# Performance work log

Measured on AMD Instinct MI355X. Metric: run time of the kernel, lower is better.

## Reference

```python
"""Two-layer hybrid decoder trunk (YOCO-style dual path).

Layer 0 (mixer A): S5-style complex-diagonal state-space layer, widened with a SiLU gate path.
Shared K/V: one RMSNorm + K/V projection of the residual stream after the last A layer.
Layer 1 (mixer B): differential attention (Diff-Transformer) that attends to the shared K/V,
with its own query / gate projections, widened with a SiLU gate path.
Every layer: sandwich RMSNorm with adaLN shift/scale (pre) and gate (post), conditioned on c.

Inputs: x (BATCH, SEQ, D_MODEL) float32, c (BATCH, D_MODEL) float32, plus parameters.
Output: (BATCH, SEQ, D_MODEL).
"""
import math
import jax, jax.numpy as jnp
from jax import lax

D_MODEL = 1024
BATCH = 8
SEQ = 4096
DEPTH = 2

N_A_LAYERS = DEPTH // 2
N_B_LAYERS = DEPTH - N_A_LAYERS
SSM_WIDTH = D_MODEL
SSM_GROUP = 16
SSM_GROUPS = SSM_WIDTH // SSM_GROUP
SSM_STATE = 64
DT_MIN = 1e-3
DT_MAX = 1e-1
N_HEADS = 8
HEAD_DIM = D_MODEL // (2 * N_HEADS)
V_DIM = 2 * HEAD_DIM
QK_WIDTH = N_HEADS * 2 * HEAD_DIM
ATTN_WIDTH = N_HEADS * V_DIM
Q_BLOCK = 128
EPS = 1e-6


def rmsnorm(x, g):
    xf = x.astype(jnp.float32)
    y = xf * lax.rsqrt(jnp.mean(xf * xf, axis=-1, keepdims=True) + EPS)
    return (y * g.astype(jnp.float32)).astype(x.dtype)


def adaln(c, w, b):
    mod = jax.nn.silu(c) @ w + b
    shift, scale, gate = jnp.split(mod, 3, axis=-1)
    return shift[:, None, :], scale[:, None, :], gate[:, None, :]


def _linear_recurrence_op(left, right):
    a_l, b_l = left
    a_r, b_r = right
    return a_l * a_r, a_r * b_l + b_r


def s5_mixer(h, w_in, lam_re, lam_im, log_dt, b_re, b_im, c_re, c_im, d_skip, w_glu, b_glu, w_out):
    bsz, seq, _ = h.shape
    u, z = jnp.split(h @ w_in, 2, axis=-1)
    uf = u.astype(jnp.float32).reshape(bsz, seq, SSM_GROUPS, SSM_GROUP)
    lam = lax.complex(lam_re.astype(jnp.float32), lam_im.astype(jnp.float32))
    dt = jnp.exp(log_dt.astype(jnp.float32))[:, None]
    lam_bar = jnp.exp(lam * dt)
    b_mat = lax.complex(b_re.astype(jnp.float32), b_im.astype(jnp.float32))
    b_bar = ((lam_bar - 1.0) / lam)[..., None] * b_mat
    bu = jnp.einsum('blgc,gpc->blgp', uf.astype(jnp.complex64), b_bar)
    a_seq = jnp.broadcast_to(lam_bar, bu.shape)
    _, states = lax.associative_scan(_linear_recurrence_op, (a_seq, bu), axis=1)
    c_mat = lax.complex(c_re.astype(jnp.float32), c_im.astype(jnp.float32))
    y = jnp.einsum('blgp,gcp->blgc', states, c_mat).real
    y = y + d_skip.astype(jnp.float32).reshape(SSM_GROUPS, SSM_GROUP) * uf
    y = jax.nn.gelu(y.reshape(bsz, seq, SSM_WIDTH))
    y = y * jax.nn.sigmoid(y @ w_glu.astype(jnp.float32) + b_glu.astype(jnp.float32))
    y = y * jax.nn.silu(z.astype(jnp.float32))
    return y.astype(h.dtype) @ w_out


def diff_attention(h, k, v, w_in, lq1, lk1, lq2, lk2, g_sub, w_out, lambda_init):
    bsz, seq, _ = h.shape
    q, z = jnp.split(h @ w_in, [QK_WIDTH], axis=-1)
    q = q.astype(jnp.float32).reshape(bsz, seq, N_HEADS, 2, HEAD_DIM)
    lam = (jnp.exp(jnp.sum(lq1.astype(jnp.float32) * lk1.astype(jnp.float32)))
           - jnp.exp(jnp.sum(lq2.astype(jnp.float32) * lk2.astype(jnp.float32))) + lambda_init)
    n_blocks = seq // Q_BLOCK
    qb = q.reshape(bsz, n_blocks, Q_BLOCK, N_HEADS, 2, HEAD_DIM).transpose(1, 0, 2, 3, 4, 5)
    kf = k.astype(jnp.float32)
    vf = v.astype(jnp.float32)
    key_pos = jnp.arange(seq)
    scale = HEAD_DIM ** -0.5

    def block(args):
        q_blk, blk = args
        s = jnp.einsum('bqhcd,bkhcd->bhcqk', q_blk, kf) * scale
        q_pos = blk * Q_BLOCK + jnp.arange(Q_BLOCK)
        mask = key_pos[None, :] <= q_pos[:, None]
        s = jnp.where(mask, s, -jnp.inf)
        p = jax.nn.softmax(s, axis=-1)
        att = p[:, :, 0] - lam * p[:, :, 1]
        return jnp.einsum('bhqk,bkhe->bqhe', att, vf)

    o = lax.map(block, (qb, jnp.arange(n_blocks)))
    o = o.transpose(1, 0, 2, 3, 4).reshape(bsz, seq, N_HEADS, V_DIM)
    o = rmsnorm(o, g_sub) * (1.0 - lambda_init)
    o = o.reshape(bsz, seq, ATTN_WIDTH) * jax.nn.silu(z.astype(jnp.float32))
    return o.astype(h.dtype) @ w_out


def setup_inputs(seed: int = 0) -> dict:
    key = jax.random.key(seed)
    ks = jax.random.split(key, 32)
    D = D_MODEL
    nrm = lambda k, shape, s: jax.random.normal(k, shape, jnp.float32) * s
    lam_im_base = jnp.pi * jnp.arange(SSM_STATE, dtype=jnp.float32)
    return {
        "x": nrm(ks[0], (BATCH, SEQ, D), 1.0),
        "c": nrm(ks[1], (BATCH, D), 1.0),
        "ada_w": nrm(ks[2], (DEPTH, D, 3 * D), D ** -0.5),
        "ada_b": nrm(ks[3], (DEPTH, 3 * D), 0.02),
        "g_pre": 1.0 + nrm(ks[4], (DEPTH, D), 0.02),
        "g_post": 1.0 + nrm(ks[5], (DEPTH, D), 0.02),
        "a_w_in": nrm(ks[6], (N_A_LAYERS, D, 2 * SSM_WIDTH), D ** -0.5),
        "a_lam_re": -0.5 + nrm(ks[7], (N_A_LAYERS, SSM_GROUPS, SSM_STATE), 0.01),
        "a_lam_im": lam_im_base + nrm(ks[8], (N_A_LAYERS, SSM_GROUPS, SSM_STATE), 0.01),
        "a_log_dt": jax.random.uniform(ks[9], (N_A_LAYERS, SSM_GROUPS), jnp.float32,
                                       math.log(DT_MIN), math.log(DT_MAX)),
        "a_b_re": nrm(ks[10], (N_A_LAYERS, SSM_GROUPS, SSM_STATE, SSM_GROUP), (2 * SSM_GROUP) ** -0.5),
        "a_b_im": nrm(ks[11], (N_A_LAYERS, SSM_GROUPS, SSM_STATE, SSM_GROUP), (2 * SSM_GROUP) ** -0.5),
        "a_c_re": nrm(ks[12], (N_A_LAYERS, SSM_GROUPS, SSM_GROUP, SSM_STATE), (2 * SSM_STATE) ** -0.5),
        "a_c_im": nrm(ks[13], (N_A_LAYERS, SSM_GROUPS, SSM_GROUP, SSM_STATE), (2 * SSM_STATE) ** -0.5),
        "a_d": nrm(ks[14], (N_A_LAYERS, SSM_WIDTH), 1.0),
        "a_w_glu": nrm(ks[15], (N_A_LAYERS, SSM_WIDTH, SSM_WIDTH), SSM_WIDTH ** -0.5),
        "a_b_glu": nrm(ks[16], (N_A_LAYERS, SSM_WIDTH), 0.02),
        "a_w_out": nrm(ks[17], (N_A_LAYERS, SSM_WIDTH, D), SSM_WIDTH ** -0.5),
        "g_kv": 1.0 + nrm(ks[18], (D,), 0.02),
        "w_k": nrm(ks[19], (D, QK_WIDTH), D ** -0.5),
        "w_v": nrm(ks[20], (D, ATTN_WIDTH), D ** -0.5),
        "b_w_in": nrm(ks[21], (N_B_LAYERS, D, QK_WIDTH + ATTN_WIDTH), D ** -0.5),
        "b_lq1": nrm(ks[22], (N_B_LAYERS, HEAD_DIM), 0.1),
        "b_lk1": nrm(ks[23], (N_B_LAYERS, HEAD_DIM), 0.1),
        "b_lq2": nrm(ks[24], (N_B_LAYERS, HEAD_DIM), 0.1),
        "b_lk2": nrm(ks[25], (N_B_LAYERS, HEAD_DIM), 0.1),
        "b_g_sub": 1.0 + nrm(ks[26], (N_B_LAYERS, V_DIM), 0.02),
        "b_w_out": nrm(ks[27], (N_B_LAYERS, ATTN_WIDTH, D), ATTN_WIDTH ** -0.5),
    }


def reference(x, c, ada_w, ada_b, g_pre, g_post, a_w_in, a_lam_re, a_lam_im, a_log_dt,
              a_b_re, a_b_im, a_c_re, a_c_im, a_d, a_w_glu, a_b_glu, a_w_out,
              g_kv, w_k, w_v, b_w_in, b_lq1, b_lk1, b_lq2, b_lk2, b_g_sub, b_w_out):
    bsz, seq, _ = x.shape
    h = x
    k = None
    v = None
    for layer in range(DEPTH):
        shift, scale, gate = adaln(c, ada_w[layer], ada_b[layer])
        h_in = rmsnorm(h, g_pre[layer]) * (1.0 + scale) + shift
        if layer < N_A_LAYERS:
            i = layer
            y = s5_mixer(h_in, a_w_in[i], a_lam_re[i], a_lam_im[i], a_log_dt[i], a_b_re[i], a_b_im[i],
                         a_c_re[i], a_c_im[i], a_d[i], a_w_glu[i], a_b_glu[i], a_w_out[i])
        else:
            if layer == N_A_LAYERS:
                kv_in = rmsnorm(h, g_kv)
                k = (kv_in @ w_k).reshape(bsz, seq, N_HEADS, 2, HEAD_DIM)
                v = (kv_in @ w_v).reshape(bsz, seq, N_HEADS, V_DIM)
            j = layer - N_A_LAYERS
            lambda_init = 0.8 - 0.6 * math.exp(-0.3 * layer)
            y = diff_attention(h_in, k, v, b_w_in[j], b_lq1[j], b_lk1[j], b_lq2[j], b_lk2[j],
                               b_g_sub[j], b_w_out[j], lambda_init)
        h = h + gate * rmsnorm(y, g_post[layer])
    return h
```

## Files before the change

### kernel.hip

```cpp
#include <hip/hip_runtime.h>
#include <cstdio>
#include <cstdint>
#include <cmath>
#define FASTMASK 0x3fff
#define ONE_LAUNCH 1
typedef unsigned short bf16_t;
constexpr int NB = 8, SEQL = 4096, DM = 1024, MTOK = NB * SEQL;
constexpr int NGRP = 64, NTILE = MTOK / 16;
constexpr int US_P = 384, YG_P = 256;
constexpr float LAMBDA_INIT = 0.35550907f;
constexpr float ONE_M_LI = 1.0f - LAMBDA_INIT;
constexpr float RMS_EPS = 1e-6f;
constexpr float QC2 = 0.125f * 1.4426950408889634f;

__device__ __forceinline__ float bf2f(bf16_t v) { return __uint_as_float((unsigned)v << 16); }
__device__ __forceinline__ unsigned f2bf_u(float f) { unsigned u = __float_as_uint(f); return (u + 0x7fffu + ((u >> 16) & 1u)) >> 16; }
__device__ __forceinline__ bf16_t f2bf(float f) { return (bf16_t)f2bf_u(f); }
__device__ __forceinline__ unsigned pk2bf(float lo, float hi) { return f2bf_u(lo) | (f2bf_u(hi) << 16); }
__device__ __forceinline__ float silu_f(float v) { return v / (1.0f + __expf(-v)); }
__device__ __forceinline__ float sigmoid_f(float v) { return 1.0f / (1.0f + __expf(-v)); }
__device__ __forceinline__ float gelu_tanh_f(float v) {
    const float u = 0.7978845608028654f * (v + 0.044715f * v * v * v);
    const float e = __expf(2.0f * u);
    const float t = 1.0f - 2.0f / (e + 1.0f);
    return 0.5f * v * (1.0f + t);
}
__device__ __forceinline__ float wave_sum_f(float v) {
#pragma unroll
    for (int o = 1; o < 64; o <<= 1) v += __shfl_xor(v, o);
    return v;
}
__device__ __forceinline__ float wave_max_f(float v) {
#pragma unroll
    for (int o = 1; o < 64; o <<= 1) v = fmaxf(v, __shfl_xor(v, o));
    return v;
}
__device__ __forceinline__ size_t us_off(int g, int tile, int col) { return ((size_t)g * NTILE + tile) * US_P + col; }
__device__ __forceinline__ size_t yg_off(int g, int tile, int col) { return ((size_t)g * NTILE + tile) * YG_P + col; }
// ... 216 lines not shown
    const int gwv = blockIdx.x * 4 + w;
    const int h = gwv & 7, m = gwv >> 3, b = m / SEQL, qi = m % SEQL;
    qs[w][lane] = bf2f(Q[(size_t)m * DM + h * 128 + lane]); qs[w][64 + lane] = bf2f(Q[(size_t)m * DM + h * 128 + 64 + lane]);
    __syncthreads();
    float m0 = -1e30f, m1 = -1e30f, l0 = 0.f, l1 = 0.f, a00 = 0.f, a01 = 0.f, a10 = 0.f, a11 = 0.f;
    const size_t rb = (size_t)b * SEQL;
    for (int kc = 0; kc * 64 <= qi; ++kc) {
        const int key = kc * 64 + lane; const bool valid = key <= qi;
        float s0 = 0.f, s1 = 0.f;
        { const bf16_t* kr = K + (rb + (valid ? key : qi)) * DM + h * 128;
#pragma unroll
          for (int ch = 0; ch < 8; ++ch) { const u32x4_t w0 = *(const u32x4_t*)(kr + ch * 8), w1 = *(const u32x4_t*)(kr + 64 + ch * 8);
#pragma unroll
            for (int i = 0; i < 4; ++i) { s0 += qs[w][ch * 8 + 2 * i] * __uint_as_float(w0[i] << 16) + qs[w][ch * 8 + 2 * i + 1] * __uint_as_float(w0[i] & 0xffff0000u);
                                          s1 += qs[w][64 + ch * 8 + 2 * i] * __uint_as_float(w1[i] << 16) + qs[w][64 + ch * 8 + 2 * i + 1] * __uint_as_float(w1[i] & 0xffff0000u); } } }
        if (!valid) { s0 = -1e30f; s1 = -1e30f; }
        const float nm0 = fmaxf(m0, wave_max_f(s0)), nm1 = fmaxf(m1, wave_max_f(s1));
        const float f0 = exp2f(m0 - nm0), f1 = exp2f(m1 - nm1);
        const float p0 = valid ? exp2f(s0 - nm0) : 0.f, p1 = valid ? exp2f(s1 - nm1) : 0.f;
        l0 = l0 * f0 + wave_sum_f(p0); l1 = l1 * f1 + wave_sum_f(p1); m0 = nm0; m1 = nm1;
        a00 *= f0; a01 *= f0; a10 *= f1; a11 *= f1;
        const int nk = min(64, qi - kc * 64 + 1);
        for (int j = 0; j < nk; ++j) {
            const float pj0 = __shfl(p0, j), pj1 = __shfl(p1, j);
            const bf16_t* vr = V + (rb + kc * 64 + j) * DM + h * 128;
            const float v0 = bf2f(vr[lane]), v1 = bf2f(vr[64 + lane]);
            a00 += pj0 * v0; a01 += pj0 * v1; a10 += pj1 * v0; a11 += pj1 * v1;
        }
    }
    const float i0 = 1.0f / l0, i1 = 1.0f / l1;
    O0[(size_t)m * DM + h * 128 + lane] = f2bf(a00 * i0); O0[(size_t)m * DM + h * 128 + 64 + lane] = f2bf(a01 * i0);
    O1[(size_t)m * DM + h * 128 + lane] = f2bf(a10 * i1); O1[(size_t)m * DM + h * 128 + 64 + lane] = f2bf(a11 * i1);
}
namespace pg8 {
#define PG8_LAS __attribute__((address_space(3)))
typedef short bf16x8 __attribute__((ext_vector_type(8)));
typedef float f32x4 __attribute__((ext_vector_type(4)));
typedef unsigned u32x4 __attribute__((ext_vector_type(4)));
constexpr int BM = 256, BK = 64, HALF = 128, HTB = HALF * BK * 2  , STAGE_BYTES = 8 * HTB, NXCD = 8, WGM = 8;

__host__ __device__ __forceinline__ int lds_byte(int r, int c) { const int st = (r >> 4) * 2 + (c >> 5), rr = r & 15, cc = c & 31, ob = rr * 64 + cc * 2; return st * 1024 + (ob ^ (((ob >> 9) & 1) << 5)); }
__host__ __device__ __forceinline__ void stage_rc(int b, int& R, int& C) { const int st = b / 1024, sb = b % 1024, swz = sb ^ (((sb >> 9) & 1) << 5); R = (st >> 1) * 16 + swz / 64; C = (st & 1) * 32 + (swz % 64) / 2; }
__host__ __device__ __forceinline__ int perm32(int rho) { const int n = rho >> 4, i = rho & 15; return 8 * (i >> 2) + 4 * n + (i & 3); }

struct Unit { int pm, pn, grp; };
struct Gemm {
    const char* A; const char* Bt; int nt, pad0;
    unsigned a_rs, a_c16; size_t a_kstep, a_tstep, a_gstep;
    unsigned b_rs, pad1; size_t b_tstep, b_gstep;
    __device__ __forceinline__ const char* abase(const Unit& u) const { return A + (size_t)u.grp * a_gstep + (size_t)u.pm * a_tstep; }
    __device__ __forceinline__ const char* bbase(const Unit& u) const { return Bt + (size_t)u.grp * b_gstep + (size_t)u.pn * b_tstep; }
};
__device__ __forceinline__ Gemm gemm_std(const void* A, int lda, const void* Bt, int ldb, int K) {
    Gemm g; g.A = (const char*)A; g.Bt = (const char*)Bt; g.nt = K / BK; g.pad0 = 0; g.a_rs = (unsigned)lda * 2u; g.a_c16 = 32u; g.a_kstep = BK * 2; g.a_tstep = (size_t)BM * lda * 2; g.a_gstep = 0;
    g.b_rs = (unsigned)ldb * 2u; g.pad1 = 0; g.b_tstep = (size_t)BM * ldb * 2; g.b_gstep = 0; return g;
}

struct Order {
    int nM, nN, nG, nwg, G, c, only;
    __device__ __forceinline__ void init(int nM_, int nN_, int nG_, int G_, int c_) { nM = nM_; nN = nN_; nG = nG_; nwg = nM * nN * nG; G = G_; c = c_; only = -1; }
    __device__ __forceinline__ bool next(int i, Unit& u) const {
        if (only >= 0) { if (i > 0) return false; i = only; }
        const long L = (long)i * G + c; if (L >= nwg) return false;
        int wgid = (int)L; { const int q = nwg / NXCD, r = nwg % NXCD, xcd = wgid % NXCD, off = wgid / NXCD; wgid = (xcd < r ? xcd * (q + 1) : r * (q + 1) + (xcd - r) * q) + off; }
        if (nG == 1) {
            const int nig = WGM * nN, gid = wgid / nig, fm = gid * WGM, gsz = (nM - fm) < WGM ? (nM - fm) : WGM;
// ... 326 lines not shown
  #undef GAPB
  #undef EX
  #undef VRD
  #undef KRD
  #undef STEP
  #undef ENDW
  { auto rr = __builtin_amdgcn_permlane32_swap(__float_as_uint(l_reg), __float_as_uint(l_reg), false, false); l_reg = __uint_as_float(rr[0]) + __uint_as_float(rr[1]); }
  if (hi == 0) wsf[32 + r32] = l_reg; asm volatile("s_waitcnt lgkmcnt(0)" ::: "memory");
  float rli[16];
  #pragma unroll
  for (int r = 0; r < 16; ++r) rli[r] = __builtin_amdgcn_rcpf(wsf[32 + crow(r, hi)]);
  bf16* Ow = O + (rowbase + q0 + wid * QBLK) * DMA + hv * D;
  { bf16* stg = (bf16*)(shm + LDS_OST) + wid * 2048;
    #pragma unroll
    for (int r = 0; r < 16; ++r) { const int orow = crow(r, hi);
      #pragma unroll
      for (int d0 = 0; d0 < 2; ++d0) stg[orow * 64 + d0 * 32 + r32] = f2bf(o[d0][r] * rli[r]); }
    asm volatile("s_waitcnt lgkmcnt(0)" ::: "memory");
    #pragma unroll
    for (int i = 0; i < 4; ++i) { const int row = i * 8 + (lane >> 3), ch = lane & 7; const u32x4 v = *(const u32x4*)(stg + row * 64 + ch * 8); ATTN_STORE16(Ow + (long)row * DMA + ch * 8, v); } }
  asm volatile("s_waitcnt lgkmcnt(0)\n\ts_barrier" ::: "memory");
  #undef DMA_K
  #undef DMA_V
  #undef CMASK
  #undef START
  #undef RESC
  #undef ROT
}
constexpr int ATTN_LDS_BYTES = LDS_BYTES;
#undef SBAR
#undef WAIT_BAR
}

constexpr int NWAVES = 8;
constexpr size_t MiB = 1u << 20;
constexpr size_t WS_CTL = 0, CTL_ZERO_BYTES = 1 * MiB;
constexpr size_t WS_MOD = 256 * 1024;
constexpr size_t WS_LAM = 1 * MiB;
constexpr size_t WS_LB16 = 1 * MiB + 4096;
constexpr size_t WS_WIN0 = 2 * MiB, WS_WGLU = 6 * MiB, WS_WOUT0 = 8 * MiB, WS_WKV = 10 * MiB, WS_WIN1 = 14 * MiB, WS_WOUT1 = 18 * MiB;
constexpr size_t WS_BTA = 20 * MiB;
constexpr size_t WS_BTB = 28 * MiB;
constexpr size_t WS_S0 = 48 * MiB, WS_S1 = 112 * MiB, WS_S2 = 176 * MiB, WS_S3 = 240 * MiB, WS_S4 = 304 * MiB, WS_S5 = 368 * MiB, WS_S6 = 432 * MiB, WS_END = 496 * MiB;
constexpr int CW_BAR = 4096;
constexpr int RING_OFF = 0, RING_BYTES = 131072;
constexpr int LDSCTL_OFF = RING_BYTES, MISC_OFF = LDSCTL_OFF + 320;
constexpr int LDS_BYTES = 147456;

#define GAS __attribute__((address_space(1)))
#define LAS __attribute__((address_space(3)))
typedef unsigned v4u __attribute__((ext_vector_type(4)));
typedef GAS unsigned gu32;
#define RLX_AGENT __ATOMIC_RELAXED, __HIP_MEMORY_SCOPE_AGENT
#define LDS_WAIT() asm volatile("s_waitcnt lgkmcnt(0)" ::: "memory")
#define VM_WAIT() asm volatile("s_waitcnt vmcnt(0)" ::: "memory")

#define XB_TMO      128
#define XB_XCNT(j)  (256  + 64 * (j))
#define XB_XSUB(j)  (1280 + 64 * (j))
#define XB_XGEN(j)  (2304 + 64 * (j))
#define XB_TOP      3328
#define XB_TOPGEN   3392
#define XCD_BAR_WORDS 3456
#define XB_SPIN_CAP (1u << 18)
__device__ __forceinline__ unsigned xb_ld(unsigned* p)              { return __hip_atomic_load(p, __ATOMIC_RELAXED, __HIP_MEMORY_SCOPE_AGENT); }
__device__ __forceinline__ unsigned xb_add(unsigned* p, unsigned v) { return __hip_atomic_fetch_add(p, v, __ATOMIC_RELAXED, __HIP_MEMORY_SCOPE_AGENT); }
// ... 61 lines not shown
    LDS_WAIT(); asm volatile("" ::: "memory");
}

struct Args {
    const float* in[28]; float* out; unsigned char* ws;
    int ph_lo, ph_hi, use_bar, flags;
};

__global__ void __launch_bounds__(NWAVES * 64, 2) mega_fwd(Args args) {
    extern __shared__ __attribute__((aligned(16))) unsigned char lds_raw[];
    LAS unsigned char* lds = (LAS unsigned char*)lds_raw;
    volatile LAS unsigned* MISC = (volatile LAS unsigned*)(lds + MISC_OFF);
    const int tid = threadIdx.x, lane = tid & 63, wave = __builtin_amdgcn_readfirstlane(tid >> 6);
    const int G = gridDim.x; const int bx = blockIdx.x; const int vcu = (G % 8 == 0) ? (bx % 8) * (G / 8) + bx / 8 : bx;
    unsigned char* ws = args.ws;
    gu32* ctl = (gu32*)(ws + WS_CTL);
    const float* x = args.in[0]; const float* cvec = args.in[1]; const float* ada_w = args.in[2]; const float* ada_b = args.in[3];
    const float* g_pre = args.in[4]; const float* g_post = args.in[5];
    float* out = args.out;
    float* mod = (float*)(ws + WS_MOD); float* lamp = (float*)(ws + WS_LAM); float* lb16 = (float*)(ws + WS_LB16);
    bf16_t* Win0 = (bf16_t*)(ws + WS_WIN0); bf16_t* Wglu = (bf16_t*)(ws + WS_WGLU); bf16_t* Wout0 = (bf16_t*)(ws + WS_WOUT0); bf16_t* Wkv = (bf16_t*)(ws + WS_WKV);
    bf16_t* Win1 = (bf16_t*)(ws + WS_WIN1); bf16_t* Wout1 = (bf16_t*)(ws + WS_WOUT1); bf16_t* BtA = (bf16_t*)(ws + WS_BTA); bf16_t* BtB = (bf16_t*)(ws + WS_BTB);
    bf16_t* A0 = (bf16_t*)(ws + WS_S0); bf16_t* US = (bf16_t*)(ws + WS_S1); bf16_t* SZ = (bf16_t*)(ws + WS_S3); bf16_t* YG = (bf16_t*)(ws + WS_S4); float* EB = (float*)(ws + WS_S0);
    bf16_t* Y2 = (bf16_t*)(ws + WS_S0); bf16_t* YO = (bf16_t*)(ws + WS_S1); bf16_t* AKV = (bf16_t*)(ws + WS_S0); bf16_t* AIN1 = (bf16_t*)(ws + WS_S2);
    bf16_t* KB = (bf16_t*)(ws + WS_S3); bf16_t* VB = (bf16_t*)(ws + WS_S4); bf16_t* QB = (bf16_t*)(ws + WS_S5); bf16_t* SZ1 = (bf16_t*)(ws + WS_S6);
    bf16_t* O0 = (bf16_t*)(ws + WS_S0); bf16_t* O1 = (bf16_t*)(ws + WS_S1); bf16_t* OG = (bf16_t*)(ws + WS_S2); bf16_t* YO1 = (bf16_t*)(ws + WS_S0);

    for (int u = tid; u < (LDS_BYTES - LDSCTL_OFF) / 4; u += NWAVES * 64) ((LAS unsigned*)(lds + LDSCTL_OFF))[u] = 0u;
    __syncthreads();
    XcdBarrier bar; bar.bar = (unsigned*)(ctl + CW_BAR); bar.x = 0; bar.st = nullptr;
    if (args.use_bar) bar = xcd_barrier_post((unsigned*)(ctl + CW_BAR), MISC + 8);
    const int lo = args.ph_lo, hi = args.ph_hi;
#define IN(k) (lo <= (k) && (k) < hi)
#define SEAM(k) do { if (IN(k) && IN((k) + 1) && args.use_bar) xcd_barrier(bar); } while (0)
    const int gw = vcu * NWAVES + wave, NGW = G * NWAVES;

    if (IN(0)) {
        for (int it = vcu; it < NGRP * 4; it += G) {
            const int g = it >> 2, qt = it & 3;
            LAS float* LBP = (LAS float*)(lds + RING_OFF);
            LAS float* BBR = LBP + 17 * 128;
            LAS float* CC = BBR + 64 * 32;
            LAS float* KM = CC + 16 * 128;
            __syncthreads();
            if (tid < 64) {
                const int p = tid;
                const float dt = expf(args.in[9][g]);
                const float lr = args.in[7][g * 64 + p], li = args.in[8][g * 64 + p];
                const float mag = expf(lr * dt); const float sn = sinf(li * dt), cs = cosf(li * dt);
                const float lbr = mag * cs, lbi = mag * sn;
                float pr = 1.f, pi = 0.f;
                for (int d = 0; d <= 16; ++d) { LBP[(d * 64 + p) * 2] = pr; LBP[(d * 64 + p) * 2 + 1] = pi; const float nr = pr * lbr - pi * lbi, ni = pr * lbi + pi * lbr; pr = nr; pi = ni; }
                if (qt == 0) { lb16[(g * 64 + p) * 2] = LBP[(16 * 64 + p) * 2]; lb16[(g * 64 + p) * 2 + 1] = LBP[(16 * 64 + p) * 2 + 1]; }
                const float nr = lbr - 1.0f, ni = lbi, den = lr * lr + li * li;
                const float cr = (nr * lr + ni * li) / den, ci = (ni * lr - nr * li) / den;
                for (int c = 0; c < 16; ++c) { const float br = args.in[10][(g * 64 + p) * 16 + c], bi = args.in[11][(g * 64 + p) * 16 + c];
                    BBR[(p * 16 + c) * 2] = cr * br - ci * bi; BBR[(p * 16 + c) * 2 + 1] = cr * bi + ci * br; }
            }
            for (int e = tid; e < 1024; e += 512) { const int co = e >> 6, p = e & 63; CC[e * 2] = args.in[12][(g * 16 + co) * 64 + p]; CC[e * 2 + 1] = args.in[13][(g * 16 + co) * 64 + p]; }
            __syncthreads();
            for (int e = tid; e < 4096; e += 512) {
                const int d = e >> 8, co = (e >> 4) & 15, ci = e & 15; float acc = 0.f;
                for (int p = 0; p < 64; ++p) { const float cr = CC[(co * 64 + p) * 2], cim = CC[(co * 64 + p) * 2 + 1], lr = LBP[(d * 64 + p) * 2], lim = LBP[(d * 64 + p) * 2 + 1];
                    const float wr_ = cr * lr - cim * lim, wi_ = cr * lim + cim * lr; acc += wr_ * BBR[(p * 16 + ci) * 2] - wi_ * BBR[(p * 16 + ci) * 2 + 1]; }
                KM[e] = acc; }
            __syncthreads();
            for (int e = tid; e < 64 * 48; e += 512) {
                const int n = 64 * qt + e / 48, pc = e % 48, s = n >> 4, co = n & 15; float v[8];
                if (pc < 32) { const int s2 = pc >> 1, ci0 = (pc & 1) * 8;
#pragma unroll
// ... 35 lines not shown
            __syncthreads();
            LAS float* sc = (LAS float*)(lds + RING_OFF);
            LAS float* red = sc + 8192;
            bool have = false;
            for (int it = vcu; it < 2 * 48; it += G) {
                if (!have) { for (int e = tid; e < 8192; e += 512) sc[e] = silu_f(cvec[e]); have = true; __syncthreads(); }
                const int l = it / 48, cc = it % 48, j = cc * 64 + lane;
                float acc[8];
#pragma unroll
                for (int b = 0; b < 8; ++b) acc[b] = 0.f;
                const float* wp = ada_w + ((size_t)l * 1024 + wave * 128) * 3072 + j;
                for (int k0 = 0; k0 < 128; k0 += 8) {
                    float w[8];
#pragma unroll
                    for (int kk = 0; kk < 8; ++kk) w[kk] = wp[(size_t)(k0 + kk) * 3072];
#pragma unroll
                    for (int kk = 0; kk < 8; ++kk)
#pragma unroll
                        for (int b = 0; b < 8; ++b) acc[b] += w[kk] * sc[b * 1024 + wave * 128 + k0 + kk];
                }
#pragma unroll
                for (int b = 0; b < 8; ++b) red[(wave * 8 + b) * 64 + lane] = acc[b];
                __syncthreads();
                { const int b = tid >> 6; float sum = ada_b[l * 3072 + j];
#pragma unroll
                  for (int w = 0; w < 8; ++w) sum += red[(w * 8 + b) * 64 + lane];
                  mod[((size_t)(l * 8 + b)) * 3072 + j] = sum; }
                __syncthreads();
            }
            if (bx == 0 && tid == 0) lamp[0] = diff_lambda(args.in[22], args.in[23], args.in[24], args.in[25]);
        }
    }
    SEAM(0);
    if (IN(1)) e_norm0(x, mod, g_pre, A0, gw, NGW, lane);
    SEAM(1);
    if (IN(2)) {
        pg8::Gemm g = pg8::gemm_std(A0, DM, Win0, DM, DM); pg8::Order S; S.init(MTOK / 256, 2048 / 256, 1, G, bx);
        pg8::EpiRow8<pg8::F_In0> E{{US, SZ}};
        pg8::gemm_phase<pg8::EpiRow8<pg8::F_In0>, true>(lds + RING_OFF, g, S, E);
    }
    SEAM(2);
    if (IN(3)) {
        pg8::Gemm g = pg8::gemm_std(US, US_P, BtA, 256, 256); g.a_gstep = (size_t)NTILE * US_P * 2; g.b_gstep = (size_t)256 * 256 * 2;
        pg8::Order S; S.init(NTILE / 256, 1, NGRP, G, bx);
        pg8::EpiRow8<pg8::F_SsmA> E{{EB}};
        pg8::gemm_phase<pg8::EpiRow8<pg8::F_SsmA>, true>(lds + RING_OFF, g, S, E);
    }
    SEAM(3);
    if (IN(4)) {
        for (int it = vcu + G * wave; it < NB * NGRP; it += G * NWAVES) {
            const int b = it / NGRP, g = it % NGRP, p = lane;
            const float lr = lb16[(g * 64 + p) * 2], li = lb16[(g * 64 + p) * 2 + 1];
            float sr = 0.f, si = 0.f;
            const float* ep = EB + ((size_t)g * NTILE + b * 256) * 128 + 2 * p;
            bf16_t* sp = US + us_off(g, b * 256, 256 + 2 * p);
            for (int t0 = 0; t0 < 256; t0 += 16) {
                float er[16], ei[16];
#pragma unroll
                for (int j = 0; j < 16; ++j) { const float2 e = *(const float2*)(ep + (size_t)(t0 + j) * 128); er[j] = e.x; ei[j] = e.y; }
#pragma unroll
                for (int j = 0; j < 16; ++j) { *(unsigned*)(sp + (size_t)(t0 + j) * US_P) = pk2bf(sr, si);
                    const float nr = lr * sr - li * si + er[j], ni = lr * si + li * sr + ei[j]; sr = nr; si = ni; }
            }
        }
    }
    SEAM(4);
    if (IN(5)) {
        pg8::Gemm g = pg8::gemm_std(US, US_P, BtB, 384, 384); g.a_gstep = (size_t)NTILE * US_P * 2; g.b_gstep = (size_t)256 * 384 * 2;
        pg8::Order S; S.init(NTILE / 256, 1, NGRP, G, bx);
        pg8::EpiRow8<pg8::F_SsmB> E{{US, args.in[14], YG}};
        pg8::gemm_phase<pg8::EpiRow8<pg8::F_SsmB>, true>(lds + RING_OFF, g, S, E);
    }
    SEAM(5);
    if (IN(6)) {
        pg8::Gemm g = pg8::gemm_std(YG, DM, Wglu, DM, DM);
        g.a_rs = 32u; g.a_c16 = (unsigned)((size_t)NTILE * YG_P * 2); g.a_kstep = (size_t)4 * NTILE * YG_P * 2; g.a_tstep = (size_t)256 * 32;
        pg8::Order S; S.init(MTOK / 256, 1024 / 256, 1, G, bx);
        pg8::EpiRow8<pg8::F_Glu> E{{YG, SZ, args.in[16], Y2}};
        pg8::gemm_phase<pg8::EpiRow8<pg8::F_Glu>, true>(lds + RING_OFF, g, S, E);
    }
    SEAM(6);
    if (IN(7)) {
        pg8::Gemm g = pg8::gemm_std(Y2, DM, Wout0, DM, DM); pg8::Order S; S.init(MTOK / 256, 1024 / 256, 1, G, bx);
        pg8::EpiRow8<pg8::F_Plain> E{{YO}};
        pg8::gemm_phase<pg8::EpiRow8<pg8::F_Plain>, true>(lds + RING_OFF, g, S, E);
    }
    SEAM(7);
    if (IN(8)) e_mid(x, YO, mod, g_post, g_pre, out, AKV, AIN1, gw, NGW, lane);
    SEAM(8);
    if (IN(9)) {
        { pg8::Gemm g = pg8::gemm_std(AKV, DM, Wkv, DM, DM); pg8::Order S; S.init(MTOK / 256, 2048 / 256, 1, G, bx);
          pg8::EpiRow8<pg8::F_Split> E{{KB, VB, 1.0f, 0}};
          pg8::gemm_phase<pg8::EpiRow8<pg8::F_Split>, true>(lds + RING_OFF, g, S, E); }
        { pg8::Gemm g = pg8::gemm_std(AIN1, DM, Win1, DM, DM); pg8::Order S; S.init(MTOK / 256, 2048 / 256, 1, G, bx);
          pg8::EpiRow8<pg8::F_Split> E{{QB, SZ1, QC2, 1}};
          pg8::gemm_phase<pg8::EpiRow8<pg8::F_Split>, true>(lds + RING_OFF, g, S, E); }
    }
    SEAM(9);
    if (IN(10)) {
        for (int i = 0;; ++i) {
            const long L = (long)i * G + vcu; if (L >= 256 * 16) break;
            const int combo = (int)(L % 256), qi = (int)(L / 256);
            const int qb = (qi & 1) ? (qi >> 1) : (15 - (qi >> 1));
            const int vh = combo & 1, c = (combo >> 1) & 1, h = (combo >> 2) & 7, b = combo >> 5;
            attn_body::attn_unit<8>(b, 2 * h + c, 2 * h + vh, qb, QB, KB, VB, c ? O1 : O0, (char*)lds_raw + RING_OFF);
        }
    }
    SEAM(10);
    if (IN(11)) e_attn_post(O0, O1, SZ1, args.in[26], lamp[0], OG, gw, NGW, lane);
    SEAM(11);
    if (IN(12)) {
        pg8::Gemm g = pg8::gemm_std(OG, DM, Wout1, DM, DM); pg8::Order S; S.init(MTOK / 256, 1024 / 256, 1, G, bx);
        pg8::EpiRow8<pg8::F_Plain> E{{YO1}};
        pg8::gemm_phase<pg8::EpiRow8<pg8::F_Plain>, true>(lds + RING_OFF, g, S, E);
    }
    SEAM(12);
    if (IN(13)) e_final(out, YO1, mod, g_post, gw, NGW, lane);
#undef IN
#undef SEAM
}

#ifndef FASTMASK
#define FASTMASK 0x3fff
#endif
#ifndef ONE_LAUNCH
#define ONE_LAUNCH 1
#endif
constexpr int NPHASE = 14;

extern "C" void kernel_launch(void* const* d_in, const int* in_sizes, int n_in, void* d_out, int out_size, void* d_ws, size_t ws_size, hipStream_t stream) {
    static int grid = 0;
    if (grid == 0) {
        if (n_in != 28 || out_size != MTOK * DM || ws_size < WS_END) { fprintf(stderr, "kernel_launch: unexpected shapes (n_in %d out %d ws %zu)\n", n_in, out_size, ws_size); grid = -1; return; }
        int dev = 0, cus = 0, per_cu = 0;
        if (hipGetDevice(&dev) != hipSuccess || hipDeviceGetAttribute(&cus, hipDeviceAttributeMultiprocessorCount, dev) != hipSuccess) { grid = -1; return; }
        if (hipFuncSetAttribute((const void*)mega_fwd, hipFuncAttributeMaxDynamicSharedMemorySize, LDS_BYTES) != hipSuccess) { fprintf(stderr, "kernel_launch: hipFuncSetAttribute failed\n"); grid = -1; return; }
        if (hipOccupancyMaxActiveBlocksPerMultiprocessor(&per_cu, (const void*)mega_fwd, NWAVES * 64, LDS_BYTES) != hipSuccess || per_cu < 1) { fprintf(stderr, "kernel_launch: occupancy query says %d\n", per_cu); }
        (void)hipGetLastError();
        grid = cus;
    }
    if (grid < 0) return;
    if (hipMemsetAsync((char*)d_ws + WS_CTL, 0, CTL_ZERO_BYTES, stream) != hipSuccess) { fprintf(stderr, "kernel_launch: memset failed\n"); return; }
    Args a{};
    for (int i = 0; i < 28; ++i) a.in[i] = (const float*)d_in[i];
// ... 35 lines not shown
```

Baseline: 1.658 ms.

## Process full 128-wide V per attention unit to halve QK^T recomputation

Adds a new attention unit that computes QK^T once per query block and multiplies the probabilities against the full 128-column V head, rather than splitting V into two 64-wide halves that each recompute the scores. The number of work units halves and the scheduler interleaves query blocks differently for load balance. The V ring slots double in size and the output accumulator grows to four fragments, which raises register and LDS pressure. A REPEAT_MASK debug facility for repeating phases is also added, but it is off by default.

```diff
diff --git a/kernel.hip b/kernel.hip
--- a/kernel.hip
+++ b/kernel.hip
@@ -4,6 +4,7 @@
 #include <cmath>
 #define FASTMASK 0x3fff
 #define ONE_LAUNCH 1
+#define REPEAT_MASK 0
 typedef unsigned short bf16_t;
 constexpr int NB = 8, SEQL = 4096, DM = 1024, MTOK = NB * SEQL;
 constexpr int NGRP = 64, NTILE = MTOK / 16;
@@ -286,6 +287,12 @@
     O0[(size_t)m * DM + h * 128 + lane] = f2bf(a00 * i0); O0[(size_t)m * DM + h * 128 + 64 + lane] = f2bf(a01 * i0);
     O1[(size_t)m * DM + h * 128 + lane] = f2bf(a10 * i1); O1[(size_t)m * DM + h * 128 + 64 + lane] = f2bf(a11 * i1);
 }
+#ifndef REPEAT_MASK
+#define REPEAT_MASK 0
+#endif
+#ifndef ATTN_V128
+#define ATTN_V128 1
+#endif
 namespace pg8 {
 #define PG8_LAS __attribute__((address_space(3)))
 typedef short bf16x8 __attribute__((ext_vector_type(8)));
@@ -678,6 +685,183 @@
 #undef WAIT_BAR
 }
 
+namespace attn3 {
+using namespace attn_body;
+constexpr int KSLOT = 8192, VSLOT = 16384;
+constexpr int L_K = 0, L_V = NSLOT * KSLOT, L_WS = L_V + NSLOT * VSLOT, L_OST = L_WS + NW * 64 * 4, L_BYTES = L_OST + NW * 4096;
+#define SBAR() __builtin_amdgcn_sched_barrier(0)
+#define WAIT_BAR(N) asm volatile("s_waitcnt vmcnt(" #N ") lgkmcnt(0)\n\ts_barrier" ::: "memory")
+template <int THRL> __device__ __forceinline__ void attn_unit(int b, int hq, int h, int qb, const bf16* Q, const bf16* __restrict__ K, const bf16* __restrict__ V, bf16* O, char* shm) {
+  const int tid = threadIdx.x, lane = tid & 63, r32 = lane & 31, hi = lane >> 5; const int wid = __builtin_amdgcn_readfirstlane(tid >> 6);
+  const long rowbase = (long)b * SEQ; const int q0 = qb * QB;
+  const bf16* Qw = Q + (rowbase + q0 + wid * QBLK) * DMA + hq * D;
+  const bf16* Kh = K + rowbase * DMA + hq * D, *Vh = V + rowbase * DMA + h * 128;
+  const unsigned lds0 = (unsigned)(uintptr_t)shm;
+  float* wsf = (float*)(shm + L_WS) + wid * 64;
+  const bf16* ksrc = Kh + (long)lane * DMA + wid * 8;
+  const bf16* vsrc = Vh + (long)(16 * (wid & 3) + (lane >> 2)) * DMA + (wid >> 2) * 32 + (lane & 3) * 8;
+  const unsigned kdst = lds0 + L_K + wid * 1024, vdst = lds0 + L_V + wid * 1024;
+  #define DMA_K(t, si) glds16(ksrc + (long)(t) * KVBLK * DMA, (unsigned)__builtin_amdgcn_readfirstlane(kdst + (si) * KSLOT))
+  #define DMA_V(t, si) do { glds16(vsrc + (long)(t) * KVBLK * DMA, (unsigned)__builtin_amdgcn_readfirstlane(vdst + (si) * VSLOT)); \
+                            glds16(vsrc + (long)(t) * KVBLK * DMA + 64, (unsigned)__builtin_amdgcn_readfirstlane(vdst + (si) * VSLOT + 8192)); } while (0)
+  const int vb0 = (int)(lds0 + L_V) + ((lane >> 4) & 1) * 32 + (lane & 3) * 8 + (4 * hi + ((lane & 15) >> 2)) * 64;
+  const char* Kbase = shm + L_K; bf16x8 kf[8];
+  const lds_cptr shm3 = (lds_cptr)shm; const lds_cptr kp0 = shm3 + L_K + hi * 1024 + r32 * 16; const lds_cptr vp0 = shm3 + L_V + ((lane >> 4) & 1) * 32 + (lane & 3) * 8 + (4 * hi + ((lane & 15) >> 2)) * 64;
+  const int NT = (q0 + QB) / KVBLK;
+  DMA_K(0, 0); DMA_V(0, 0); DMA_K(1, 1);
+  bf16x8 qr[4];
+  #pragma unroll
+  for (int d0 = 0; d0 < 4; ++d0) qr[d0] = *reinterpret_cast<const bf16x8*>(&Qw[(long)r32 * DMA + d0 * 16 + hi * 8]);
+  float mhat = 0.f, l_reg = 0.f; f32x16 o[4]; o[0] = f32x16{}; o[1] = f32x16{}; o[2] = f32x16{}; o[3] = f32x16{}; f32x16 negm = f32x16{}; asm volatile("" : "+v"(negm));
+  const int qrel = wid * QBLK + r32;
+  #define CMASK(P0, P1, t) do { int jb_ = (t) - (NT - 4); if (jb_ >= 0) cmask(P0, P1, jb_, qrel, hi); } while (0)
+  bool resc = false;
+  #define RESC() do { if (resc) { asm volatile("s_waitcnt lgkmcnt(0)" ::: "memory"); \
+      _Pragma("unroll") for (int d_ = 0; d_ < 4; ++d_) _Pragma("unroll") for (int r = 0; r < 16; ++r) o[d_][r] *= wsf[crow(r, hi)]; } } while (0)
+  f32x16 C0, C1;
+  int s_prev = 0, s_cur = 0, s_next = 1;
+  #define ROT() do { s_prev = s_cur; s_cur = s_next; s_next = (s_next == NSLOT - 1) ? 0 : s_next + 1; } while (0)
+  DMA_K(2, 2);
+  WAIT_BAR(4);
+  u32x4 pwA0, pwA1, pwA2, pwA3, pwB0, pwB1, pwB2, pwB3;
+  #define PKW(P, B) cvtpk_s(P[B], P[B + 1])
+  qkt(C0, C1, Kbase, qr, negm, r32, hi); asm volatile("s_nop 15\n\ts_nop 7" : "+v"(C0), "+v"(C1)); CMASK(C0, C1, 0);
+  { const float rm = rowmax(C0, C1); mhat = fadd_s(mhat, rm);
+    _Pragma("unroll") for (int r = 0; r < 16; ++r) { C0[r] = fsub_s(C0[r], rm); C1[r] = fsub_s(C1[r], rm); }
+    _Pragma("unroll") for (int r = 0; r < 16; ++r) negm[r] = -mhat; asm volatile("" : "+v"(negm));
+    float sacc = 0.f;
+    _Pragma("unroll") for (int r = 0; r < 16; ++r) { C0[r] = __builtin_amdgcn_exp2f(C0[r]); C1[r] = __builtin_amdgcn_exp2f(C1[r]); }
+    _Pragma("unroll") for (int r = 0; r < 16; ++r) sacc += C0[r] + C1[r];
+    l_reg = sacc;
+    pwA0 = (u32x4){PKW(C0, 0), PKW(C0, 2), PKW(C0, 4), PKW(C0, 6)}; pwA1 = (u32x4){PKW(C0, 8), PKW(C0, 10), PKW(C0, 12), PKW(C0, 14)};
+    pwA2 = (u32x4){PKW(C1, 0), PKW(C1, 2), PKW(C1, 4), PKW(C1, 6)}; pwA3 = (u32x4){PKW(C1, 8), PKW(C1, 10), PKW(C1, 12), PKW(C1, 14)}; }
+  WAIT_BAR(0);
+  DMA_K(3, 0); DMA_V(1, 1);
+  ROT();
+  kload8(kf, kp0 + s_cur * KSLOT);
+  WAIT_BAR(3);
+  s16x4 vlo[8], vhi[8];
+  #define PAF(w) __builtin_bit_cast(bf16x8, w)
+  #define VFR(i) (bf16x8){vlo[i][0], vlo[i][1], vlo[i][2], vlo[i][3], vhi[i][0], vhi[i][1], vhi[i][2], vhi[i][3]}
+  #define PIN(x) asm volatile("" : "+v"(x))
+  #define MX3(a, b, c) __builtin_fmaxf(__builtin_fmaxf((a), (b)), (c))
+  #define EX(v) __builtin_amdgcn_exp2f(v)
+  #define VRD(s, f) do { vlo[s] = vtr(vp_ + (((f) >> 2) * 4096 + ((f) & 3) * 1024)); vhi[s] = vtr(vp_ + (((f) >> 2) * 4096 + ((f) & 3) * 1024 + 512)); } while (0)
+  #define KRD(G, j) do { if (G) { kload2(kf, kp0 + s_next * KSLOT, j); SBAR(); } } while (0)
+  #define GAPB(MF, X, B, PWW) do { MF; X[B] = EX(X[B]); X[B + 1] = EX(X[B + 1]); sacc += X[B]; sacc += X[B + 1]; PIN(sacc); PWW = PKW(X, B); PIN(PWW); SBAR(); } while (0)
+  #define MFQ(a, b, c) __builtin_amdgcn_mfma_f32_32x32x16_bf16(a, b, c, 0, 0, 0)
+  #define STEP(PP0, PP1, PP2, PP3, PN0, PN1, PN2, PN3, t, GK, GV, GL) do { SBAR(); \
+    const lds_cptr vp_ = vp0 + s_prev * VSLOT; \
+    VRD(0, 0); SBAR(); C0 = MFQ(kf[0], qr[0], negm); SBAR(); \
+    VRD(4, 4); SBAR(); C1 = MFQ(kf[1], qr[0], negm); SBAR(); \
+    VRD(1, 1); SBAR(); C0 = MFQ(kf[2], qr[1], C0); SBAR(); \
+    VRD(5, 5); SBAR(); C1 = MFQ(kf[3], qr[1], C1); SBAR(); \
+    VRD(2, 2); SBAR(); C0 = MFQ(kf[4], qr[2], C0); SBAR(); \
+    VRD(6, 6); SBAR(); C1 = MFQ(kf[5], qr[2], C1); SBAR(); \
+    VRD(3, 3); SBAR(); C0 = MFQ(kf[6], qr[3], C0); SBAR(); \
+    VRD(7, 7); SBAR(); C1 = MFQ(kf[7], qr[3], C1); SBAR(); \
+    if (GK) { DMA_K((t) + 3, s_cur); } if (GV) { DMA_V((t) + 1, s_next); } \
+    CMASK(C0, C1, t); \
+    { float a = MX3(C0[0], C0[1], C1[0]), b = MX3(C0[2], C0[3], C1[1]); a = MX3(a, C1[2], C1[3]); \
+      _Pragma("unroll") for (int r = 4; r < 16; r += 4) { a = MX3(a, C0[r], C0[r + 1]); b = MX3(b, C0[r + 2], C0[r + 3]); a = MX3(a, C1[r], C1[r + 1]); b = MX3(b, C1[r + 2], C1[r + 3]); } \
+      float rm = __builtin_fmaxf(a, b); { auto rr = __builtin_amdgcn_permlane32_swap(__float_as_uint(rm), __float_as_uint(rm), false, false); rm = __builtin_fmaxf(__uint_as_float(rr[0]), __uint_as_float(rr[1])); } \
+      resc = false; \
+      if (__builtin_expect(__any(rm > (float)THRL), 0)) { const float dl = __builtin_fmaxf(rm, 0.f); mhat += dl; \
+        _Pragma("unroll") for (int r = 0; r < 16; ++r) { C0[r] -= dl; C1[r] -= dl; } \
+        _Pragma("unroll") for (int r = 0; r < 16; ++r) negm[r] = -mhat; asm volatile("" : "+v"(negm)); \
+        const float f = __builtin_amdgcn_exp2f(-dl); l_reg *= f; if (hi == 0) wsf[r32] = f; resc = true; } } \
+    SBAR(); float sacc = 0.f; \
+    GAPB(o[0] = MFQ(PAF(PP0), VFR(0), o[0]), C0, 0,  PN0[0]); VRD(0, 8);  SBAR(); \
+    GAPB(o[1] = MFQ(PAF(PP0), VFR(4), o[1]), C0, 2,  PN0[1]); VRD(4, 12); SBAR(); \
+    GAPB(o[0] = MFQ(PAF(PP1), VFR(1), o[0]), C0, 4,  PN0[2]); VRD(1, 9);  SBAR(); \
+    GAPB(o[1] = MFQ(PAF(PP1), VFR(5), o[1]), C0, 6,  PN0[3]); VRD(5, 13); SBAR(); \
+    GAPB(o[0] = MFQ(PAF(PP2), VFR(2), o[0]), C0, 8,  PN1[0]); VRD(2, 10); SBAR(); \
+    GAPB(o[1] = MFQ(PAF(PP2), VFR(6), o[1]), C0, 10, PN1[1]); VRD(6, 14); SBAR(); \
+    GAPB(o[0] = MFQ(PAF(PP3), VFR(3), o[0]), C0, 12, PN1[2]); VRD(3, 11); SBAR(); \
+    GAPB(o[1] = MFQ(PAF(PP3), VFR(7), o[1]), C0, 14, PN1[3]); VRD(7, 15); SBAR(); \
+    GAPB(o[2] = MFQ(PAF(PP0), VFR(0), o[2]), C1, 0,  PN2[0]); \
+    GAPB(o[3] = MFQ(PAF(PP0), VFR(4), o[3]), C1, 2,  PN2[1]); \
+    KRD(GL, 0); GAPB(o[2] = MFQ(PAF(PP1), VFR(1), o[2]), C1, 4,  PN2[2]); \
+    KRD(GL, 1); GAPB(o[3] = MFQ(PAF(PP1), VFR(5), o[3]), C1, 6,  PN2[3]); \
+    KRD(GL, 2); GAPB(o[2] = MFQ(PAF(PP2), VFR(2), o[2]), C1, 8,  PN3[0]); \
+    KRD(GL, 3); GAPB(o[3] = MFQ(PAF(PP2), VFR(6), o[3]), C1, 10, PN3[1]); \
+    GAPB(o[2] = MFQ(PAF(PP3), VFR(3), o[2]), C1, 12, PN3[2]); \
+    GAPB(o[3] = MFQ(PAF(PP3), VFR(7), o[3]), C1, 14, PN3[3]); \
+    l_reg += sacc; \
+    } while (0)
+  #define STEP_AB(t, GK, GV, GL) STEP(pwA0, pwA1, pwA2, pwA3, pwB0, pwB1, pwB2, pwB3, t, GK, GV, GL)
+  #define STEP_BA(t, GK, GV, GL) STEP(pwB0, pwB1, pwB2, pwB3, pwA0, pwA1, pwA2, pwA3, t, GK, GV, GL)
+  int t = 1;
+  #undef CMASK
+  #define CMASK(P0, P1, t) do {} while (0)
+  for (; t + 5 < NT; t += 2) {
+    STEP_AB(t, true, true, true);     WAIT_BAR(3); RESC(); ROT();
+    STEP_BA(t + 1, true, true, true); WAIT_BAR(3); RESC(); ROT();
+  }
+  #undef CMASK
+  #define CMASK(P0, P1, t) do { int jb_ = (t) - (NT - 4); if (jb_ >= 0) cmask(P0, P1, jb_, qrel, hi); } while (0)
+  #define ENDW(tt) do { if ((tt) + 3 < NT) { WAIT_BAR(3); } else if ((tt) + 2 < NT) { WAIT_BAR(2); } else { WAIT_BAR(0); } } while (0)
+  for (; t + 1 < NT; t += 2) {
+    STEP_AB(t, (t + 3 < NT), (t + 1 < NT), (t + 1 < NT));         ENDW(t);     RESC(); ROT();
+    STEP_BA(t + 1, (t + 4 < NT), (t + 2 < NT), (t + 2 < NT));     ENDW(t + 1); RESC(); ROT();
+  }
+  STEP_AB(NT - 1, false, false, false); RESC();
+  { SBAR();
+    const int vb = vb0 + s_cur * VSLOT;
+    #pragma unroll
+    for (int d0 = 0; d0 < 4; ++d0) { s16x4 lo[4], hh[4];
+      #pragma unroll
+      for (int ks = 0; ks < 4; ++ks) {
+        asm volatile("ds_read_b64_tr_b16 %0,%1 offset:%c2" : "=&v"(lo[ks]) : "v"(vb), "i"(d0 * 4096 + ks * 1024) : "memory");
+        asm volatile("ds_read_b64_tr_b16 %0,%1 offset:%c2" : "=&v"(hh[ks]) : "v"(vb), "i"(d0 * 4096 + ks * 1024 + 512) : "memory"); }
+      asm volatile("s_waitcnt lgkmcnt(0)" ::: "memory"); SBAR();
+      #define PK(k) (bf16x8){lo[k][0], lo[k][1], lo[k][2], lo[k][3], hh[k][0], hh[k][1], hh[k][2], hh[k][3]}
+      o[d0] = MFQ(PAF(pwB0), PK(0), o[d0]); o[d0] = MFQ(PAF(pwB1), PK(1), o[d0]); o[d0] = MFQ(PAF(pwB2), PK(2), o[d0]); o[d0] = MFQ(PAF(pwB3), PK(3), o[d0]);
+      #undef PK
+    } }
+  { auto rr = __builtin_amdgcn_permlane32_swap(__float_as_uint(l_reg), __float_as_uint(l_reg), false, false); l_reg = __uint_as_float(rr[0]) + __uint_as_float(rr[1]); }
+  if (hi == 0) wsf[32 + r32] = l_reg; asm volatile("s_waitcnt lgkmcnt(0)" ::: "memory");
+  float rli[16];
+  #pragma unroll
+  for (int r = 0; r < 16; ++r) rli[r] = __builtin_amdgcn_rcpf(wsf[32 + crow(r, hi)]);
+  bf16* Ow = O + (rowbase + q0 + wid * QBLK) * DMA + h * 128;
+  { bf16* stg = (bf16*)(shm + L_OST) + wid * 2048;
+    #pragma unroll
+    for (int ps = 0; ps < 2; ++ps) {
+      #pragma unroll
+      for (int r = 0; r < 16; ++r) { const int orow = crow(r, hi);
+        #pragma unroll
+        for (int d0 = 0; d0 < 2; ++d0) stg[orow * 64 + d0 * 32 + r32] = f2bf(o[2 * ps + d0][r] * rli[r]); }
+      asm volatile("s_waitcnt lgkmcnt(0)" ::: "memory");
+      #pragma unroll
+      for (int i = 0; i < 4; ++i) { const int row = i * 8 + (lane >> 3), ch = lane & 7; const u32x4 v = *(const u32x4*)(stg + row * 64 + ch * 8); *(u32x4*)(Ow + (long)row * DMA + ps * 64 + ch * 8) = v; }
+      asm volatile("s_waitcnt lgkmcnt(0)" ::: "memory");
+    } }
+  asm volatile("s_waitcnt lgkmcnt(0)\n\ts_barrier" ::: "memory");
+  #undef DMA_K
+  #undef DMA_V
+  #undef CMASK
+  #undef RESC
+  #undef ROT
+  #undef PKW
+  #undef PAF
+  #undef VFR
+  #undef PIN
+  #undef MX3
+  #undef EX
+  #undef VRD
+  #undef KRD
+  #undef GAPB
+  #undef MFQ
+  #undef STEP
+  #undef STEP_AB
+  #undef STEP_BA
+  #undef ENDW
+}
+#undef SBAR
+#undef WAIT_BAR
+}
+
 constexpr int NWAVES = 8;
 constexpr size_t MiB = 1u << 20;
 constexpr size_t WS_CTL = 0, CTL_ZERO_BYTES = 1 * MiB;
@@ -805,10 +989,11 @@
     if (args.use_bar) bar = xcd_barrier_post((unsigned*)(ctl + CW_BAR), MISC + 8);
     const int lo = args.ph_lo, hi = args.ph_hi;
 #define IN(k) (lo <= (k) && (k) < hi)
+#define REPS(k) (1 + ((REPEAT_MASK >> (k)) & 1))
 #define SEAM(k) do { if (IN(k) && IN((k) + 1) && args.use_bar) xcd_barrier(bar); } while (0)
     const int gw = vcu * NWAVES + wave, NGW = G * NWAVES;
 
-    if (IN(0)) {
+    if (IN(0)) for (int rep_ = 0; rep_ < REPS(0); ++rep_) {
         for (int it = vcu; it < NGRP * 4; it += G) {
             const int g = it >> 2, qt = it & 3;
             LAS float* LBP = (LAS float*)(lds + RING_OFF);
@@ -910,22 +1095,22 @@
         }
     }
     SEAM(0);
-    if (IN(1)) e_norm0(x, mod, g_pre, A0, gw, NGW, lane);
+    if (IN(1)) for (int rep_ = 0; rep_ < REPS(1); ++rep_) e_norm0(x, mod, g_pre, A0, gw, NGW, lane);
     SEAM(1);
-    if (IN(2)) {
+    if (IN(2)) for (int rep_ = 0; rep_ < REPS(2); ++rep_) {
         pg8::Gemm g = pg8::gemm_std(A0, DM, Win0, DM, DM); pg8::Order S; S.init(MTOK / 256, 2048 / 256, 1, G, bx);
         pg8::EpiRow8<pg8::F_In0> E{{US, SZ}};
         pg8::gemm_phase<pg8::EpiRow8<pg8::F_In0>, true>(lds + RING_OFF, g, S, E);
     }
     SEAM(2);
-    if (IN(3)) {
+    if (IN(3)) for (int rep_ = 0; rep_ < REPS(3); ++rep_) {
         pg8::Gemm g = pg8::gemm_std(US, US_P, BtA, 256, 256); g.a_gstep = (size_t)NTILE * US_P * 2; g.b_gstep = (size_t)256 * 256 * 2;
         pg8::Order S; S.init(NTILE / 256, 1, NGRP, G, bx);
         pg8::EpiRow8<pg8::F_SsmA> E{{EB}};
         pg8::gemm_phase<pg8::EpiRow8<pg8::F_SsmA>, true>(lds + RING_OFF, g, S, E);
     }
     SEAM(3);
-    if (IN(4)) {
+    if (IN(4)) for (int rep_ = 0; rep_ < REPS(4); ++rep_) {
         for (int it = vcu + G * wave; it < NB * NGRP; it += G * NWAVES) {
             const int b = it / NGRP, g = it % NGRP, p = lane;
             const float lr = lb16[(g * 64 + p) * 2], li = lb16[(g * 64 + p) * 2 + 1];
@@ -943,14 +1128,14 @@
         }
     }
     SEAM(4);
-    if (IN(5)) {
+    if (IN(5)) for (int rep_ = 0; rep_ < REPS(5); ++rep_) {
         pg8::Gemm g = pg8::gemm_std(US, US_P, BtB, 384, 384); g.a_gstep = (size_t)NTILE * US_P * 2; g.b_gstep = (size_t)256 * 384 * 2;
         pg8::Order S; S.init(NTILE / 256, 1, NGRP, G, bx);
         pg8::EpiRow8<pg8::F_SsmB> E{{US, args.in[14], YG}};
         pg8::gemm_phase<pg8::EpiRow8<pg8::F_SsmB>, true>(lds + RING_OFF, g, S, E);
     }
     SEAM(5);
-    if (IN(6)) {
+    if (IN(6)) for (int rep_ = 0; rep_ < REPS(6); ++rep_) {
         pg8::Gemm g = pg8::gemm_std(YG, DM, Wglu, DM, DM);
         g.a_rs = 32u; g.a_c16 = (unsigned)((size_t)NTILE * YG_P * 2); g.a_kstep = (size_t)4 * NTILE * YG_P * 2; g.a_tstep = (size_t)256 * 32;
         pg8::Order S; S.init(MTOK / 256, 1024 / 256, 1, G, bx);
@@ -958,15 +1143,15 @@
         pg8::gemm_phase<pg8::EpiRow8<pg8::F_Glu>, true>(lds + RING_OFF, g, S, E);
     }
     SEAM(6);
-    if (IN(7)) {
+    if (IN(7)) for (int rep_ = 0; rep_ < REPS(7); ++rep_) {
         pg8::Gemm g = pg8::gemm_std(Y2, DM, Wout0, DM, DM); pg8::Order S; S.init(MTOK / 256, 1024 / 256, 1, G, bx);
         pg8::EpiRow8<pg8::F_Plain> E{{YO}};
         pg8::gemm_phase<pg8::EpiRow8<pg8::F_Plain>, true>(lds + RING_OFF, g, S, E);
     }
     SEAM(7);
-    if (IN(8)) e_mid(x, YO, mod, g_post, g_pre, out, AKV, AIN1, gw, NGW, lane);
+    if (IN(8)) for (int rep_ = 0; rep_ < REPS(8); ++rep_) e_mid(x, YO, mod, g_post, g_pre, out, AKV, AIN1, gw, NGW, lane);
     SEAM(8);
-    if (IN(9)) {
+    if (IN(9)) for (int rep_ = 0; rep_ < REPS(9); ++rep_) {
         { pg8::Gemm g = pg8::gemm_std(AKV, DM, Wkv, DM, DM); pg8::Order S; S.init(MTOK / 256, 2048 / 256, 1, G, bx);
           pg8::EpiRow8<pg8::F_Split> E{{KB, VB, 1.0f, 0}};
           pg8::gemm_phase<pg8::EpiRow8<pg8::F_Split>, true>(lds + RING_OFF, g, S, E); }
@@ -976,6 +1161,16 @@
     }
     SEAM(9);
     if (IN(10)) {
+#if ATTN_V128
+        for (int i = 0;; ++i) {
+            const long L = (long)i * G + vcu; if (L >= 128 * 16) break;
+            const int pr = (int)(L % 256), qi = (int)(L / 256);
+            const int combo = pr >> 1, j = pr & 1;
+            const int k4 = qi >> 1; const int qb = (qi & 1) ? (4 * k4 + 3 - j) : (4 * k4 + j);
+            const int c = combo & 1, h = (combo >> 1) & 7, b = combo >> 4;
+            attn3::attn_unit<8>(b, 2 * h + c, h, qb, QB, KB, VB, c ? O1 : O0, (char*)lds_raw + RING_OFF);
+        }
+#else
         for (int i = 0;; ++i) {
             const long L = (long)i * G + vcu; if (L >= 256 * 16) break;
             const int combo = (int)(L % 256), qi = (int)(L / 256);
@@ -983,11 +1178,12 @@
             const int vh = combo & 1, c = (combo >> 1) & 1, h = (combo >> 2) & 7, b = combo >> 5;
             attn_body::attn_unit<8>(b, 2 * h + c, 2 * h + vh, qb, QB, KB, VB, c ? O1 : O0, (char*)lds_raw + RING_OFF);
         }
+#endif
     }
     SEAM(10);
-    if (IN(11)) e_attn_post(O0, O1, SZ1, args.in[26], lamp[0], OG, gw, NGW, lane);
+    if (IN(11)) for (int rep_ = 0; rep_ < REPS(11); ++rep_) e_attn_post(O0, O1, SZ1, args.in[26], lamp[0], OG, gw, NGW, lane);
     SEAM(11);
-    if (IN(12)) {
+    if (IN(12)) for (int rep_ = 0; rep_ < REPS(12); ++rep_) {
         pg8::Gemm g = pg8::gemm_std(OG, DM, Wout1, DM, DM); pg8::Order S; S.init(MTOK / 256, 1024 / 256, 1, G, bx);
         pg8::EpiRow8<pg8::F_Plain> E{{YO1}};
         pg8::gemm_phase<pg8::EpiRow8<pg8::F_Plain>, true>(lds + RING_OFF, g, S, E);
```

New measurement: 1.454 ms. -12.3%, faster.
